# Optimization experiments

Measured on AMD Instinct MI355X. Metric: run time of the kernel, lower is better.

## Reference

```python
import math
import jax
import jax.numpy as jnp
from jax import lax
import numpy as np

D_MODEL = 4096
BATCH = 2
SEQ = 8192
DEPTH = 2

EPS = 1e-6
SSD_W = 2048
SSD_HEAD_DIM = 64
SSD_HEADS = SSD_W // SSD_HEAD_DIM
SSD_GROUPS = 8
SSD_STATE = 128
SSD_CONV = 4
SSD_CHUNK = 128
SSD_CONV_DIM = SSD_W + 2 * SSD_GROUPS * SSD_STATE
SWA_W = 1024
SWA_HEAD_DIM = 64
SWA_HEADS = SWA_W // SWA_HEAD_DIM
SWA_KV_HEADS = 4
WINDOW = 128
REL_BUCKETS = 32
REL_MAX_DIST = 128
GLA_W = 1024
GLA_HEADS = 4
GLA_DV = GLA_W // GLA_HEADS
GLA_DK = GLA_DV // 2
GLA_K_TOT = GLA_HEADS * GLA_DK
GLA_RANK = 16
GLA_TAU = 16.0
GLA_CHUNK = 64
D_MIX = SSD_W + SWA_W + GLA_W
D_FF = 11008
FFN_CONV = 3
SPLIT_SIZES = (SSD_W, SSD_CONV_DIM, SSD_HEADS,
               SWA_W, SWA_KV_HEADS * SWA_HEAD_DIM, SWA_KV_HEADS * SWA_HEAD_DIM,
               GLA_K_TOT, GLA_K_TOT, GLA_W, GLA_W, GLA_RANK)
D_IN = sum(SPLIT_SIZES)


def rmsnorm(x, w):
    xf = x.astype(jnp.float32)
    y = xf * lax.rsqrt(jnp.mean(xf * xf, axis=-1, keepdims=True) + EPS)
    return (y * w.astype(jnp.float32)).astype(x.dtype)


def causal_dwconv(x, w, b):
    K = w.shape[0]
    S = x.shape[1]
    xp = jnp.pad(x, ((0, 0), (K - 1, 0), (0, 0)))
    y = b
    for i in range(K):
        y = y + xp[:, i:i + S] * w[i]
    return y


def t5_bucket(dist):
    max_exact = REL_BUCKETS // 2
    d = jnp.maximum(dist.astype(jnp.float32), 1.0)
    large = max_exact + (jnp.log(d / max_exact) / math.log(REL_MAX_DIST / max_exact)
                         * (REL_BUCKETS - max_exact)).astype(jnp.int32)
    large = jnp.minimum(large, REL_BUCKETS - 1)
    return jnp.where(dist < max_exact, dist, large)


def t5_window_bias(rel_bias):
    qi = jnp.arange(WINDOW)[:, None]
    kj = jnp.arange(2 * WINDOW)[None, :]
    dist = jnp.clip(qi + WINDOW - kj, 0, WINDOW - 1)
    b = rel_bias[t5_bucket(dist)]
    b = jnp.transpose(b, (2, 0, 1))
    return b.reshape(SWA_KV_HEADS, SWA_HEADS // SWA_KV_HEADS, WINDOW, 2 * WINDOW).astype(jnp.float32)


def ssd_chunked(x, dt, A, Bm, Cm):
    b, s, h, p = x.shape
    g, n = Bm.shape[2], Bm.shape[3]
    r = h // g
    L = SSD_CHUNK
    c = s // L
    xd = (x * dt[..., None]).reshape(b, c, L, g, r, p)
    a_cs = jnp.cumsum((dt * A).reshape(b, c, L, g, r), axis=2)
    Bc = Bm.reshape(b, c, L, g, n)
    Cc = Cm.reshape(b, c, L, g, n)
    tril = jnp.tril(jnp.ones((L, L), bool))
    seg = a_cs[:, :, :, None] - a_cs[:, :, None, :]
    decay = jnp.exp(jnp.where(tril[:, :, None, None], seg, -jnp.inf))
    cb = jnp.einsum('bclgn,bcsgn->bclsg', Cc, Bc)
    y_diag = jnp.einsum('bclsgr,bcsgrp->bclgrp', cb[..., None] * decay, xd)
    decay_to_end = jnp.exp(a_cs[:, :, -1:] - a_cs)
    states = jnp.einsum('bcsgn,bcsgrp->bcgrpn', Bc, xd * decay_to_end[..., None])
    chunk_decay = jnp.exp(a_cs[:, :, -1])

    def step(hs, inp):
        st, dec = inp
        return hs * dec[..., None, None] + st, hs

    h0 = jnp.zeros((b, g, r, p, n), jnp.float32)
    _, prev = lax.scan(step, h0, (jnp.moveaxis(states, 1, 0), jnp.moveaxis(chunk_decay, 1, 0)))
    prev = jnp.moveaxis(prev, 0, 1)
    y_off = jnp.einsum('bclgn,bcgrpn->bclgrp', Cc, prev) * jnp.exp(a_cs)[..., None]
    return (y_diag + y_off).reshape(b, s, h, p)


def ssd_mixer(z, xbc, dt_raw, conv_w, conv_b, dt_bias, a_log, d_skip, norm_w):
    Bsz, S, _ = z.shape
    f32 = jnp.float32
    xbc = jax.nn.silu(causal_dwconv(xbc, conv_w, conv_b))
    xs, Bm, Cm = jnp.split(xbc, [SSD_W, SSD_W + SSD_GROUPS * SSD_STATE], axis=-1)
    xs = xs.astype(f32).reshape(Bsz, S, SSD_HEADS, SSD_HEAD_DIM)
    Bm = Bm.astype(f32).reshape(Bsz, S, SSD_GROUPS, SSD_STATE)
    Cm = Cm.astype(f32).reshape(Bsz, S, SSD_GROUPS, SSD_STATE)
    dt = jax.nn.softplus(dt_raw.astype(f32) + dt_bias.astype(f32))
    A = -jnp.exp(a_log.astype(f32))
    y = ssd_chunked(xs, dt, A, Bm, Cm) + xs * d_skip.astype(f32)[:, None]
    y = y.reshape(Bsz, S, SSD_W) * jax.nn.silu(z.astype(f32))
    yg = y.reshape(Bsz, S, SSD_GROUPS, SSD_W // SSD_GROUPS)
    yg = yg * lax.rsqrt(jnp.mean(yg * yg, axis=-1, keepdims=True) + EPS)
    return (yg.reshape(Bsz, S, SSD_W) * norm_w.astype(f32)).astype(z.dtype)


def swa_mixer(q, k, v, sinks, bias, norm_w):
    Bsz, S, _ = q.shape
    W = WINDOW
    nb = S // W
    G = SWA_HEADS // SWA_KV_HEADS
    f32 = jnp.float32
    qb = q.reshape(Bsz, nb, W, SWA_KV_HEADS, G, SWA_HEAD_DIM)
    k = k.reshape(Bsz, S, SWA_KV_HEADS, SWA_HEAD_DIM)
    v = v.reshape(Bsz, S, SWA_KV_HEADS, SWA_HEAD_DIM)

    def band(t):
        prev = jnp.pad(t, ((0, 0), (W, 0), (0, 0), (0, 0)))[:, :S]
        shp = (Bsz, nb, W, SWA_KV_HEADS, SWA_HEAD_DIM)
        return jnp.concatenate([prev.reshape(shp), t.reshape(shp)], axis=2)

    kb, vb = band(k), band(v)
    s = jnp.einsum('bnqhgd,bnkhd->bnhgqk', qb, kb).astype(f32) * (SWA_HEAD_DIM ** -0.5) + bias
    qi = jnp.arange(W)[:, None]
    kj = jnp.arange(2 * W)[None, :]
    dist = qi + W - kj
    valid = (dist >= 0) & (dist < W)
    valid_blk = jnp.where((jnp.arange(nb) == 0)[:, None, None], valid & (kj >= W), valid)
    s = jnp.where(valid_blk[None, :, None, None], s, -jnp.inf)
    sk = sinks.astype(f32).reshape(SWA_KV_HEADS, G)[None, None, :, :, None, None]
    m = jnp.maximum(jnp.max(s, axis=-1, keepdims=True), sk)
    p = jnp.exp(s - m)
    p = p / (jnp.sum(p, axis=-1, keepdims=True) + jnp.exp(sk - m))
    o = jnp.einsum('bnhgqk,bnkhd->bnqhgd', p.astype(v.dtype), vb).reshape(Bsz, S, SWA_W)
    return rmsnorm(o, norm_w)


def gla_mixer(q, k, v, g_out, g_lr, w_gate, b_gate, norm_w):
    Bsz, S, _ = q.shape
    L = GLA_CHUNK
    c = S // L
    f32 = jnp.float32
    log_a = jax.nn.log_sigmoid(g_lr.astype(f32) @ w_gate.astype(f32) + b_gate.astype(f32)) / GLA_TAU
    shp_k = (Bsz, c, L, GLA_HEADS, GLA_DK)
    q = q.astype(f32).reshape(shp_k) * (GLA_DK ** -0.5)
    k = k.astype(f32).reshape(shp_k)
    v = v.astype(f32).reshape(Bsz, c, L, GLA_HEADS, GLA_DV)
    b_cum = jnp.cumsum(log_a.reshape(shp_k), axis=2)
    q_dec = q * jnp.exp(b_cum)
    k_inv = k * jnp.exp(-b_cum)
    causal = jnp.tril(jnp.ones((L, L), bool))
    att = jnp.where(causal, jnp.einsum('bclhk,bcshk->bchls', q_dec, k_inv), 0.0)
    o = jnp.einsum('bchls,bcshv->bclhv', att, v)
    k_end = k * jnp.exp(b_cum[:, :, -1:] - b_cum)
    states = jnp.einsum('bcshk,bcshv->bchkv', k_end, v)
    decay = jnp.exp(b_cum[:, :, -1])

    def step(st_c, inp):
        st, dec = inp
        return st_c * dec[..., None] + st, st_c

    s0 = jnp.zeros((Bsz, GLA_HEADS, GLA_DK, GLA_DV), f32)
    _, prev = lax.scan(step, s0, (jnp.moveaxis(states, 1, 0), jnp.moveaxis(decay, 1, 0)))
    prev = jnp.moveaxis(prev, 0, 1)
    o = o + jnp.einsum('bclhk,bchkv->bclhv', q_dec, prev)
    o = o.reshape(Bsz, S, GLA_HEADS, GLA_DV)
    o = o * lax.rsqrt(jnp.mean(o * o, axis=-1, keepdims=True) + EPS) * norm_w.astype(f32)
    o = o.reshape(Bsz, S, GLA_W) * jax.nn.silu(g_out.astype(f32))
    return o.astype(g_out.dtype)


def setup_inputs(seed: int = 0) -> dict:
    key = jax.random.key(seed)
    ks = jax.random.split(key, 24)
    f32 = jnp.float32
    Ld = DEPTH

    def nrm(k, shape, scale):
        return jax.random.normal(k, shape, f32) * scale

    def gain(k, shape):
        return 1.0 + 0.02 * jax.random.normal(k, shape, f32)

    dt0 = jnp.exp(jax.random.uniform(ks[5], (Ld, SSD_HEADS), f32, math.log(1e-3), math.log(1e-1)))
    dt_bias = dt0 + jnp.log(-jnp.expm1(-dt0))
    a_log = jnp.log(jax.random.uniform(ks[6], (Ld, SSD_HEADS), f32, 1.0, 16.0))
    return {
        "x": nrm(ks[0], (BATCH, SEQ, D_MODEL), 1.0),
        "attn_norm": gain(ks[1], (Ld, D_MODEL)),
        "w_in": nrm(ks[2], (Ld, D_MODEL, D_IN), D_MODEL ** -0.5),
        "ssd_conv_w": nrm(ks[3], (Ld, SSD_CONV, SSD_CONV_DIM), SSD_CONV ** -0.5),
        "ssd_conv_b": nrm(ks[4], (Ld, SSD_CONV_DIM), 0.02),
        "ssd_dt_bias": dt_bias,
        "ssd_a_log": a_log,
        "ssd_d": 1.0 + 0.1 * jax.random.normal(ks[7], (Ld, SSD_HEADS), f32),
        "ssd_norm": gain(ks[8], (Ld, SSD_W)),
        "swa_sinks": nrm(ks[9], (Ld, SWA_HEADS), 1.0),
        "swa_norm": gain(ks[10], (Ld, SWA_W)),
        "gla_w_gate": nrm(ks[11], (Ld, GLA_RANK, GLA_K_TOT), GLA_RANK ** -0.5),
        "gla_b_gate": nrm(ks[12], (Ld, GLA_K_TOT), 0.5),
        "gla_norm": gain(ks[13], (Ld, GLA_DV)),
        "w_out": nrm(ks[14], (Ld, D_MIX, D_MODEL), D_MIX ** -0.5),
        "ffn_norm": gain(ks[15], (Ld, D_MODEL)),
        "w_gate": nrm(ks[16], (Ld, D_MODEL, D_FF), D_MODEL ** -0.5),
        "w_up": nrm(ks[17], (Ld, D_MODEL, D_FF), D_MODEL ** -0.5),
        "ffn_conv_w": nrm(ks[18], (Ld, FFN_CONV, D_FF), FFN_CONV ** -0.5),
        "ffn_conv_b": nrm(ks[19], (Ld, D_FF), 0.02),
        "w_down": nrm(ks[20], (Ld, D_FF, D_MODEL), D_FF ** -0.5),
        "rel_bias": nrm(ks[21], (REL_BUCKETS, SWA_HEADS), 0.5),
        "final_norm": gain(ks[22], (D_MODEL,)),
    }


def reference(x, attn_norm, w_in, ssd_conv_w, ssd_conv_b, ssd_dt_bias, ssd_a_log, ssd_d, ssd_norm,
              swa_sinks, swa_norm, gla_w_gate, gla_b_gate, gla_norm, w_out, ffn_norm, w_gate, w_up,
              ffn_conv_w, ffn_conv_b, w_down, rel_bias, final_norm):
    bias = t5_window_bias(rel_bias)
    split_at = [int(i) for i in np.cumsum(SPLIT_SIZES)[:-1]]
    for l in range(DEPTH):
        h = rmsnorm(x, attn_norm[l])
        proj = h @ w_in[l]
        (z, xbc, dt_raw, sq, sk, sv, gq, gk, gv, gg, glr) = jnp.split(proj, split_at, axis=-1)
        y_a = ssd_mixer(z, xbc, dt_raw, ssd_conv_w[l], ssd_conv_b[l], ssd_dt_bias[l],
                        ssd_a_log[l], ssd_d[l], ssd_norm[l])
        y_b = swa_mixer(sq, sk, sv, swa_sinks[l], bias, swa_norm[l])
        y_c = gla_mixer(gq, gk, gv, gg, glr, gla_w_gate[l], gla_b_gate[l], gla_norm[l])
        x = x + jnp.concatenate([y_a, y_b, y_c], axis=-1) @ w_out[l]
        h = rmsnorm(x, ffn_norm[l])
        gate = causal_dwconv(h @ w_gate[l], ffn_conv_w[l], ffn_conv_b[l])
        x = x + (jax.nn.silu(gate) * (h @ w_up[l])) @ w_down[l]
    return rmsnorm(x, final_norm)
```

## Files before the change

### kernel.hip

```cpp
#include <hip/hip_runtime.h>
#include <cstdio>
#include <cstdint>
namespace pg8 {
#define PG8_LAS __attribute__((address_space(3)))
typedef unsigned short bf16_t;
typedef short bf16x8 __attribute__((ext_vector_type(8)));
typedef float f32x4 __attribute__((ext_vector_type(4)));
typedef unsigned u32x4 __attribute__((ext_vector_type(4)));
constexpr int BM = 256, BK = 64, HALF = 128, HTB = HALF * BK * 2  , STAGE_BYTES = 8 * HTB, NXCD = 8, WGM = 8;

__host__ __device__ __forceinline__ int lds_byte(int r, int c) { const int st = (r >> 4) * 2 + (c >> 5), rr = r & 15, cc = c & 31, ob = rr * 64 + cc * 2; return st * 1024 + (ob ^ (((ob >> 9) & 1) << 5)); }
__host__ __device__ __forceinline__ void stage_rc(int b, int& R, int& C) { const int st = b / 1024, sb = b % 1024, swz = sb ^ (((sb >> 9) & 1) << 5); R = (st >> 1) * 16 + swz / 64; C = (st & 1) * 32 + (swz % 64) / 2; }
__host__ __device__ __forceinline__ int perm32(int rho) { const int n = rho >> 4, i = rho & 15; return 8 * (i >> 2) + 4 * n + (i & 3); }

struct Unit { int pm, pn; };
struct Gemm { const bf16_t* A; const bf16_t* Bt; int M, N, K; };

struct StaticOrder {
    int nM, nN, nwg, G, c;
    __host__ __device__ void init(int M, int N, int G_, int c_) { nM = M / BM; nN = N / BM; nwg = nM * nN; G = G_; c = c_; }
    __host__ __device__ bool next(int i, Unit& u) const {
        const long L = (long)i * G + c; if (L >= nwg) return false;
        int wgid = (int)L; { const int q = nwg / NXCD, r = nwg % NXCD, xcd = wgid % NXCD, off = wgid / NXCD; wgid = (xcd < r ? xcd * (q + 1) : r * (q + 1) + (xcd - r) * q) + off; }
        const int nig = WGM * nN, gid = wgid / nig, fm = gid * WGM, gsz = (nM - fm) < WGM ? (nM - fm) : WGM;
        u.pm = fm + ((wgid % nig) % gsz); u.pn = (wgid % nig) / gsz; return true;
    }
    __device__ __forceinline__ void a_ready(const Unit&) const {}
    __device__ __forceinline__ void done(const Unit&) const {}
};

typedef float f32x2c __attribute__((ext_vector_type(2)));
typedef __bf16 bf16x2c __attribute__((ext_vector_type(2)));
__device__ __forceinline__ unsigned cvt_pk_bf16(float lo, float hi) { const f32x2c v = {lo, hi}; return __builtin_bit_cast(unsigned, __builtin_convertvector(v, bf16x2c)); }

struct EpiBf16 {
    static constexpr bool PERM = true, AFTER_DRAIN = false;
    bf16_t* O; int ldc;
    __device__ __forceinline__ void operator()(const f32x4 (&acc)[2][2][4][2], const Unit& u, int wr, int wc, int fr, int fq) const {
        const int row0 = u.pm * BM + wr * 64 + fr; const int col0 = u.pn * BM + wc * 32 + 8 * fq;
#pragma unroll
        for (int ai = 0; ai < 2; ++ai)
#pragma unroll
            for (int m = 0; m < 4; ++m) { bf16_t* rowp = O + (size_t)(row0 + ai * HALF + m * 16) * ldc + col0;
#pragma unroll
                for (int bj = 0; bj < 2; ++bj) { const f32x4 v0 = acc[ai][bj][m][0], v1 = acc[ai][bj][m][1];
                    u32x4 w; w.x = cvt_pk_bf16(v0[0], v0[1]); w.y = cvt_pk_bf16(v0[2], v0[3]); w.z = cvt_pk_bf16(v1[0], v1[1]); w.w = cvt_pk_bf16(v1[2], v1[3]);
                    *(u32x4*)(rowp + bj * HALF) = w; } }
    }
};
template <int CTRL> __device__ __forceinline__ float dpp_old(float old, float v) { return __int_as_float(__builtin_amdgcn_update_dpp(__float_as_int(old), __float_as_int(v), CTRL, 0xf, 0xf, false)); }
struct EpiGateUp {
    static constexpr bool PERM = true, AFTER_DRAIN = false;
    bf16_t* ACT; const float* cw; const float* cb; float* HTG; float* HTU; float* HBG; int dff;
    __device__ __forceinline__ void operator()(const f32x4 (&acc)[2][2][4][2], const Unit& u, int wr, int wc, int fr, int fq) const {
        const int j0 = u.pn * 128 + wc * 32 + 8 * fq;
        float w0[8], w1[8], w2[8], bb[8];
#pragma unroll
        for (int h = 0; h < 2; ++h) { const f32x4 a = *(const f32x4*)(cw + j0 + 4 * h), b = *(const f32x4*)(cw + dff + j0 + 4 * h), c = *(const f32x4*)(cw + 2 * dff + j0 + 4 * h), d = *(const f32x4*)(cb + j0 + 4 * h);
#pragma unroll
            for (int e = 0; e < 4; ++e) { w0[4 * h + e] = a[e]; w1[4 * h + e] = b[e]; w2[4 * h + e] = c[e]; bb[4 * h + e] = d[e]; } }
#pragma unroll
        for (int ai = 0; ai < 2; ++ai) {
            const int rowb = u.pm * BM + ai * HALF + wr * 64; const size_t blk = (size_t)(rowb >> 6);
#pragma unroll
            for (int m = 0; m < 4; ++m) {
                const int row = rowb + 16 * m + fr; float o[8];
#pragma unroll
                for (int n = 0; n < 2; ++n)
#pragma unroll
                    for (int e = 0; e < 4; ++e) { const int k = 4 * n + e; const float g0 = acc[ai][0][m][n][e], up = acc[ai][1][m][n][e]; const float gp = m > 0 ? acc[ai][0][m > 0 ? m - 1 : 0][n][e] : 0.f;
                        const float g1 = dpp_old<0x111>(dpp_old<0x121>(0.f, gp), g0), g2 = dpp_old<0x112>(dpp_old<0x122>(0.f, gp), g0);
                        const float gc = bb[k] + w0[k] * g2 + w1[k] * g1 + w2[k] * g0; o[k] = gc * __builtin_amdgcn_rcpf(1.f + __expf(-gc)) * up; }
                u32x4 w; w.x = cvt_pk_bf16(o[0], o[1]); w.y = cvt_pk_bf16(o[2], o[3]); w.z = cvt_pk_bf16(o[4], o[5]); w.w = cvt_pk_bf16(o[6], o[7]);
                if (!(m == 0 && fr < 2)) *(u32x4*)(ACT + (size_t)row * dff + j0) = w;
                if (m == 0 && fr < 2) { float* pg = HTG + (blk * 2 + fr) * dff + j0; float* pu = HTU + (blk * 2 + fr) * dff + j0;
                    *(f32x4*)pg = acc[ai][0][0][0]; *(f32x4*)(pg + 4) = acc[ai][0][0][1]; *(f32x4*)pu = acc[ai][1][0][0]; *(f32x4*)(pu + 4) = acc[ai][1][0][1]; }
                if (m == 3 && fr >= 14) { float* pg = HBG + (blk * 2 + (fr - 14)) * dff + j0; *(f32x4*)pg = acc[ai][0][3][0]; *(f32x4*)(pg + 4) = acc[ai][0][3][1]; }
            }
        }
    }
};
struct EpiProjConv {
    static constexpr bool PERM = true, AFTER_DRAIN = false;
    bf16_t* O; int ldc; bf16_t* XBC; const float* cw; const float* cb; float* HT; float* HB;
    __device__ __forceinline__ void operator()(const f32x4 (&acc)[2][2][4][2], const Unit& u, int wr, int wc, int fr, int fq) const {
        if (u.pn < 8 || u.pn >= 24) {
            const int row0 = u.pm * BM + wr * 64 + fr; const int col0 = u.pn * BM + wc * 32 + 8 * fq;
#pragma unroll
            for (int ai = 0; ai < 2; ++ai)
#pragma unroll
                for (int m = 0; m < 4; ++m) { bf16_t* rowp = O + (size_t)(row0 + ai * HALF + m * 16) * ldc + col0;
#pragma unroll
                    for (int bj = 0; bj < 2; ++bj) { const f32x4 v0 = acc[ai][bj][m][0], v1 = acc[ai][bj][m][1];
                        u32x4 w; w.x = cvt_pk_bf16(v0[0], v0[1]); w.y = cvt_pk_bf16(v0[2], v0[3]); w.z = cvt_pk_bf16(v1[0], v1[1]); w.w = cvt_pk_bf16(v1[2], v1[3]);
                        *(u32x4*)(rowp + bj * HALF) = w; } }
            return;
        }
#pragma unroll
        for (int bj = 0; bj < 2; ++bj) {
            const int c0 = (u.pn - 8) * BM + bj * HALF + wc * 32 + 8 * fq;
            float wv[4][8], bb[8];
#pragma unroll
            for (int h = 0; h < 2; ++h) { const f32x4 d = *(const f32x4*)(cb + c0 + 4 * h);
#pragma unroll
                for (int e = 0; e < 4; ++e) bb[4 * h + e] = d[e];
#pragma unroll
                for (int i = 0; i < 4; ++i) { const f32x4 a = *(const f32x4*)(cw + i * 4096 + c0 + 4 * h);
// ... 243 lines not shown
};

__device__ __forceinline__ XcdBarrier xcd_barrier_post(unsigned* bar, volatile LAS unsigned* st) {
    XcdBarrier b; b.bar = bar; b.x = xb_xcc_id(); b.st = st;
    if (threadIdx.x == 0) (void)xb_add(&bar[XB_XCNT(b.x)], 1u);
    return b;
}
__device__ __forceinline__ void xcd_barrier_complete(unsigned* bar, unsigned x, unsigned& nloc, unsigned& nx) {
    const unsigned G = gridDim.x * gridDim.y * gridDim.z;
    unsigned sum, cnt, mine, sp = 0u;
    for (;;) {
        sum = 0u; cnt = 0u; mine = 0u;
#pragma unroll
        for (unsigned j = 0; j < 16; ++j) { const unsigned c = xb_ld(&bar[XB_XCNT(j)]); sum += c; cnt += (c > 0u) ? 1u : 0u; mine = (j == x) ? c : mine; }
        if (sum == G) break;
        __builtin_amdgcn_s_sleep(1);
        if ((++sp & 255u) == 0u) { if (xb_ld(&bar[XB_TMO])) break; if (sp > XB_SPIN_CAP) { atomicAdd(&bar[XB_TMO], 1u); break; } }
    }
    nloc = mine > 0u ? mine : 1u; nx = cnt > 0u ? cnt : 1u;
}

__device__ __forceinline__ void xcd_barrier(const XcdBarrier& b) {
    asm volatile("s_waitcnt vmcnt(0)" ::: "memory");
    __syncthreads();
    if (threadIdx.x == 0) {
        unsigned* bar = b.bar;
        __builtin_amdgcn_s_waitcnt(0);
        unsigned nloc = b.st[0], nx = b.st[1];
        if (nloc == 0u) { xcd_barrier_complete(bar, b.x, nloc, nx); b.st[0] = nloc; b.st[1] = nx; }
        const unsigned old = xb_add(&bar[XB_XSUB(b.x)], 1u);
        const unsigned gen = old / nloc;
        if (old + 1u == (gen + 1u) * nloc) {
            __builtin_amdgcn_fence(__ATOMIC_RELEASE, "agent");
            asm volatile("s_waitcnt vmcnt(0)" ::: "memory");
            const unsigned og = xb_add(&bar[XB_TOP], 1u);
            const unsigned tg = og / nx;
            if (og + 1u == (tg + 1u) * nx) xb_add(&bar[XB_TOPGEN], 1u);
            else XB_SPIN(xb_ld(&bar[XB_TOPGEN]) == tg, bar);
            __builtin_amdgcn_fence(__ATOMIC_ACQUIRE, "agent");
            xb_add(&bar[XB_XGEN(b.x)], 1u);
            asm volatile("s_waitcnt vmcnt(0)" ::: "memory");
        } else {
            XB_SPIN(xb_ld(&bar[XB_XGEN(b.x)]) == gen, bar);
            __builtin_amdgcn_fence(__ATOMIC_ACQUIRE, "agent");
            asm volatile("s_waitcnt vmcnt(0)" ::: "memory");
        }
    }
    __syncthreads();
}

struct Args { const float* in[N_IN]; float* out; unsigned char* ws; int ph_lo, ph_hi, li, pad; };
struct Ctx {
    LAS unsigned char* lds;
    int tid, lane, wave, G, bid;
    const float* const* in; float* out; unsigned char* ws;
};
__device__ const unsigned char T5_BUCKET[128] = {0, 1, 2, 3, 4, 5, 6, 7, 8, 9, 10, 11, 12, 13, 14, 15, 16, 16, 16, 17, 17, 18, 18, 18, 19, 19, 19, 20, 20, 20, 20, 21, 21, 21, 21, 22, 22, 22, 22, 22, 23, 23, 23, 23, 23, 23, 24, 24, 24, 24, 24, 24, 25, 25, 25, 25, 25, 25, 25, 26, 26, 26, 26, 26, 26, 26, 26, 27, 27, 27, 27, 27, 27, 27, 27, 27, 27, 28, 28, 28, 28, 28, 28, 28, 28, 28, 28, 29, 29, 29, 29, 29, 29, 29, 29, 29, 29, 29, 29, 30, 30, 30, 30, 30, 30, 30, 30, 30, 30, 30, 30, 30, 30, 31, 31, 31, 31, 31, 31, 31, 31, 31, 31, 31, 31, 31, 31, 31};

struct TItem { const float* src; bf16* dst; int N, K, nvalid; };
constexpr int CV_NITEMS = 32 * 86 * 3 + 32 * 32 + 86 * 32;
__device__ __forceinline__ TItem titem_decode(Ctx& C, int l, int it) {
    constexpr int I_IN = 32 * 86, I_OUT = 32 * 32, I_G = 32 * 86;
    TItem t; int r = it, kb, nb;
    if (r < I_IN) { kb = r / 86; nb = r % 86; t.N = DIN; t.K = DM; t.src = C.in[I_W_IN] + (size_t)l * DM * DIN; t.dst = (bf16*)(C.ws + WS_WIN) + (size_t)(128 * nb) * DM; }
    else if ((r -= I_IN) < I_OUT) { kb = r / 32; nb = r % 32; t.N = DM; t.K = DM; t.src = C.in[I_W_OUT] + (size_t)l * DM * DM; t.dst = (bf16*)(C.ws + WS_WOUT) + (size_t)(128 * nb) * DM; }
    else if ((r -= I_OUT) < I_G) { kb = r / 86; nb = r % 86; t.N = DFF; t.K = DM; t.src = C.in[I_W_GATE] + (size_t)l * DM * DFF; t.dst = (bf16*)(C.ws + WS_WGU) + (size_t)(256 * nb) * DM; }
    else if ((r -= I_G) < I_G) { kb = r / 86; nb = r % 86; t.N = DFF; t.K = DM; t.src = C.in[I_W_UP] + (size_t)l * DM * DFF; t.dst = (bf16*)(C.ws + WS_WGU) + (size_t)(256 * nb + 128) * DM; }
    else { r -= I_G; kb = r / 32; nb = r % 32; t.N = DM; t.K = DFF; t.src = C.in[I_W_DOWN] + (size_t)l * DFF * DM; t.dst = (bf16*)(C.ws + WS_WDN) + (size_t)(128 * nb) * DFF; }
    t.src += (size_t)(128 * kb) * t.N + 128 * nb; t.dst += 128 * kb;
    const int rem = t.N - 128 * nb; t.nvalid = rem >= 128 ? 128 : (rem > 0 ? rem : 0);
    return t;
}
__device__ __forceinline__ void titem_load(const TItem& t, f32x4 (&v)[8], int wave, int lane) {
    const bool nv = 4 * (lane & 31) < t.nvalid; const float* p = t.src + (size_t)(16 * wave + 2 * (lane >> 5)) * t.N + 4 * (lane & 31);
#pragma unroll
    for (int i = 0; i < 4; ++i) { v[2 * i] = nv ? *(const GAS f32x4*)(p + (size_t)(4 * i) * t.N) : (f32x4){0.f, 0.f, 0.f, 0.f}; v[2 * i + 1] = nv ? *(const GAS f32x4*)(p + (size_t)(4 * i + 1) * t.N) : (f32x4){0.f, 0.f, 0.f, 0.f}; }
}
__device__ __forceinline__ void titem_store(const TItem& t, const f32x4 (&v)[8], LAS unsigned* T, int tid, int wave, int lane) {
    __syncthreads();
    { const int kd = 8 * wave + (lane >> 5);
#pragma unroll
      for (int i = 0; i < 4; ++i)
#pragma unroll
          for (int e = 0; e < 4; ++e) T[(4 * (lane & 31) + e) * 65 + kd + 2 * i] = pg8::cvt_pk_bf16(v[2 * i][e], v[2 * i + 1][e]); }
    __syncthreads();
    const int ch = tid & 15;
#pragma unroll
    for (int ps = 0; ps < 4; ++ps) { const int n = 32 * ps + (tid >> 4); const LAS unsigned* s = T + n * 65 + 4 * ch;
        v4u o; o.x = s[0]; o.y = s[1]; o.z = s[2]; o.w = s[3];
        *(GAS v4u*)(t.dst + (size_t)n * t.K + 8 * ch) = o; }
}
__device__ __forceinline__ void convert_weights(Ctx& C, int l) {
    LAS unsigned* T = (LAS unsigned*)C.lds;
    int it = C.bid; if (it >= CV_NITEMS) return;
    TItem cur = titem_decode(C, l, it); f32x4 va[8], vb[8];
    titem_load(cur, va, C.wave, C.lane);
    for (;;) {
        int nx = it + C.G; TItem tn = cur; const bool hn = nx < CV_NITEMS;
        if (hn) { tn = titem_decode(C, l, nx); titem_load(tn, vb, C.wave, C.lane); }
        titem_store(cur, va, T, C.tid, C.wave, C.lane);
        if (!hn) break;
        nx += C.G; const bool hn2 = nx < CV_NITEMS; TItem t2 = tn;
        if (hn2) { t2 = titem_decode(C, l, nx); titem_load(t2, va, C.wave, C.lane); }
        titem_store(tn, vb, T, C.tid, C.wave, C.lane);
        if (!hn2) break;
        cur = t2; it = nx;
    }
    __syncthreads();
}
__device__ __forceinline__ void rmsnorm_row_bf16(const float* xrow, const float* w, bf16* orow, int lane) {
    const GAS f32x4* xr = (const GAS f32x4*)xrow + lane; const GAS f32x4* wr = (const GAS f32x4*)w + lane;
    f32x4 v[16]; float ss = 0.f;
#pragma unroll
    for (int j = 0; j < 16; ++j) { v[j] = xr[64 * j]; ss += (v[j].x * v[j].x + v[j].y * v[j].y) + (v[j].z * v[j].z + v[j].w * v[j].w); }
    const float rstd = 1.f / sqrtf(wave_sum(ss) * (1.f / DM) + EPS);
    GAS v2u* o8 = (GAS v2u*)orow + lane;
#pragma unroll
    for (int j = 0; j < 16; ++j) { const f32x4 g = wr[64 * j]; v2u o; o.x = pk2(v[j].x * rstd * g.x, v[j].y * rstd * g.y); o.y = pk2(v[j].z * rstd * g.z, v[j].w * rstd * g.w); o8[64 * j] = o; }
}
__device__ __forceinline__ void rmsnorm_phase(Ctx& C, const float* X, const float* w, bf16* H) {
    const int gw = C.bid * NWAVES + C.wave, NGW = C.G * NWAVES;
    for (int m = gw; m < M; m += NGW) rmsnorm_row_bf16(X + (size_t)m * DM, w, H + (size_t)m * DM, C.lane);
}
__device__ __forceinline__ void final_norm_phase(Ctx& C, float* X, const float* w) {
    const int gw = C.bid * NWAVES + C.wave, NGW = C.G * NWAVES;
    for (int m = gw; m < M; m += NGW) {
        GAS f32x4* xr = (GAS f32x4*)(X + (size_t)m * DM) + C.lane; const GAS f32x4* wr = (const GAS f32x4*)w + C.lane;
        f32x4 v[16]; float ss = 0.f;
#pragma unroll
        for (int j = 0; j < 16; ++j) { v[j] = xr[64 * j]; ss += (v[j].x * v[j].x + v[j].y * v[j].y) + (v[j].z * v[j].z + v[j].w * v[j].w); }
        const float rstd = 1.f / sqrtf(wave_sum(ss) * (1.f / DM) + EPS);
#pragma unroll
        for (int j = 0; j < 16; ++j) { const f32x4 g = wr[64 * j]; xr[64 * j] = v[j] * rstd * g; }
    }
}

typedef short bf16x8 __attribute__((ext_vector_type(8)));
typedef short s16x4 __attribute__((ext_vector_type(4)));
__device__ __forceinline__ f32x4 mfma16(bf16x8 a, bf16x8 b, f32x4 c) { return __builtin_amdgcn_mfma_f32_16x16x32_bf16(a, b, c, 0, 0, 0); }
__device__ __forceinline__ bf16x8 pack8(f32x4 lo, f32x4 hi) { v4u w; w.x = pg8::cvt_pk_bf16(lo.x, lo.y); w.y = pg8::cvt_pk_bf16(lo.z, lo.w); w.z = pg8::cvt_pk_bf16(hi.x, hi.y); w.w = pg8::cvt_pk_bf16(hi.z, hi.w); return __builtin_bit_cast(bf16x8, w); }
__device__ __forceinline__ bf16x8 gfrag(const bf16* Mx, size_t ld, int row0, int k0, int lane) { return *(const GAS bf16x8*)(Mx + (size_t)(row0 + (lane & 15)) * ld + k0 + 8 * (lane >> 4)); }
__device__ __forceinline__ bf16x8 trfrag(const LAS unsigned char* img, int stride, int r0, int r1, int col0, int lane) {
    const int q = (lane & 15) >> 2, p = lane & 3;
    const s16x4 a = __builtin_amdgcn_ds_read_tr16_b64_v4i16((LAS s16x4*)(img + (r0 + q) * stride + (col0 + 4 * p) * 2));
    const s16x4 b = __builtin_amdgcn_ds_read_tr16_b64_v4i16((LAS s16x4*)(img + (r1 + q) * stride + (col0 + 4 * p) * 2));
    return __builtin_shufflevector(a, b, 0, 1, 2, 3, 4, 5, 6, 7);
}
__device__ __forceinline__ float xsum4(float v) { v += __shfl_xor(v, 16); v += __shfl_xor(v, 32); return v; }
__device__ __forceinline__ float xmax4(float v) { v = fmaxf(v, __shfl_xor(v, 16)); v = fmaxf(v, __shfl_xor(v, 32)); return v; }

constexpr int SWA_VSTRIDE = 144;
constexpr int SWA_V_BYTES = 192 * SWA_VSTRIDE;
__device__ __forceinline__ void swa_unit_mfma(Ctx& C, int l, int unit) {
    const int b = unit >> 7, qb = unit & 127, q0 = qb * 64;
    const int tid = C.tid, lane = C.lane, w = C.wave, c = lane & 15, hq = lane >> 4;
    LAS unsigned char* Vimg = C.lds;
    LAS float* tb = (LAS float*)(C.lds + 30720);
    LAS float* ssqx = (LAS float*)(C.lds + 30720 + 12288);
    const bf16* PROJ = (const bf16*)(C.ws + WS_PROJ); float* OSWA = (float*)(C.ws + WS_OSWA); bf16* Y = (bf16*)(C.ws + WS_Y);
    const bf16* Pb = PROJ + (size_t)b * SEQ * DINP;
    __syncthreads();
    for (int i = tid; i < 16 * 192; i += NTHR) { const int hd = i / 192, x = i % 192, dist = x - 32; tb[i] = (dist >= 0 && dist < 128) ? C.in[I_REL_BIAS][T5_BUCKET[dist] * SWA_H + hd] : 0.f; }
    if (tid < 16 * 9) *(LAS v4u*)(Vimg + (192 + tid / 9) * SWA_VSTRIDE + 16 * (tid % 9)) = (v4u){0u, 0u, 0u, 0u};
    const int g = w >> 1, qhalf = w & 1;
    float ssq0 = 0.f, ssq1 = 0.f;
    for (int kvh = 0; kvh < 4; ++kvh) {
        const int head = kvh * 4 + g;
        __syncthreads();
#pragma unroll
        for (int it = 0; it < 3; ++it) { const int idx = tid + NTHR * it, j = idx >> 3, cg = idx & 7; int s = q0 - 128 + j; s = s < 0 ? 0 : s;
            const v4u v = *(const GAS v4u*)(Pb + (size_t)s * DINP + C_SV + kvh * 64 + 8 * cg); *(LAS v4u*)(Vimg + j * SWA_VSTRIDE + 16 * cg) = v; }
        __syncthreads();
        const float sink = C.in[I_SWA_SINKS][l * SWA_H + head];
#pragma nounroll
        for (int qt = 0; qt < 2; ++qt) {
            const int j0 = 32 * qhalf + 16 * qt;
            const bf16x8 qf0 = gfrag(Pb + C_SQ + head * 64, DINP, q0 + j0, 0, lane), qf1 = gfrag(Pb + C_SQ + head * 64, DINP, q0 + j0, 32, lane);
            f32x4 sacc[10];
#pragma unroll
            for (int kt = 0; kt < 10; ++kt) {
                int srow = q0 - 128 + j0 + 16 * kt + c; srow = srow < 0 ? 0 : srow; srow = srow > q0 + 63 ? q0 + 63 : srow;
                const bf16* kp = Pb + (size_t)srow * DINP + C_SK + kvh * 64 + 8 * hq;
                const bf16x8 k0 = *(const GAS bf16x8*)kp, k1 = *(const GAS bf16x8*)(kp + 32);
                f32x4 a = (f32x4){0.f, 0.f, 0.f, 0.f}; a = mfma16(k0, qf0, a); a = mfma16(k1, qf1, a); sacc[kt] = a;
            }
            float mx = sink;
#pragma unroll
            for (int kt = 0; kt < 10; ++kt)
#pragma unroll
                for (int r = 0; r < 4; ++r) { const int dist = c + 128 - 16 * kt - 4 * hq - r; const int s = q0 - 128 + j0 + 16 * kt + 4 * hq + r;
                    const bool valid = (dist >= 0) && (dist < 128) && (s >= 0);
                    const float sc = valid ? sacc[kt][r] * 0.125f + tb[head * 192 + dist + 32] : -1e30f;
                    sacc[kt][r] = sc; mx = fmaxf(mx, sc); }
            mx = xmax4(mx); float sum = 0.f;
#pragma unroll
            for (int kt = 0; kt < 10; ++kt)
#pragma unroll
                for (int r = 0; r < 4; ++r) { const float p = __expf(sacc[kt][r] - mx); sacc[kt][r] = p; sum += p; }
            sum = xsum4(sum); const float inv = 1.f / (sum + __expf(sink - mx));
            f32x4 oacc[4];
#pragma unroll
            for (int dt = 0; dt < 4; ++dt) oacc[dt] = (f32x4){0.f, 0.f, 0.f, 0.f};
#pragma unroll
            for (int ks = 0; ks < 5; ++ks) { const bf16x8 pf = pack8(sacc[2 * ks], sacc[2 * ks + 1]);
#pragma unroll
                for (int dt = 0; dt < 4; ++dt) oacc[dt] = mfma16(trfrag(Vimg, SWA_VSTRIDE, j0 + 32 * ks + 4 * hq, j0 + 32 * ks + 16 + 4 * hq, 16 * dt, lane), pf, oacc[dt]); }
            float sq = 0.f; float* op = OSWA + (size_t)(b * SEQ + q0 + j0 + c) * SWA_W + head * 64 + 4 * hq;
#pragma unroll
            for (int dt = 0; dt < 4; ++dt) { const f32x4 o = oacc[dt] * inv; sq += (o.x * o.x + o.y * o.y) + (o.z * o.z + o.w * o.w); *(GAS f32x4*)(op + 16 * dt) = o; }
            if (qt == 0) ssq0 += sq; else ssq1 += sq;
        }
    }
    ssq0 = xsum4(ssq0); ssq1 = xsum4(ssq1);
    if (hq == 0) { ssqx[w * 32 + c] = ssq0; ssqx[w * 32 + 16 + c] = ssq1; }
    asm volatile("s_waitcnt vmcnt(0)" ::: "memory");
    __syncthreads();
// ... 245 lines not shown
#pragma unroll
    for (int st = 0; st < 8; ++st) { f32x4 a = (f32x4){0.f, 0.f, 0.f, 0.f};
        if (st <= w) {
#pragma unroll
            for (int ks = 0; ks < 4; ++ks) a = mfma16(gfrag(XBC + row0 * SSD_CD + 2048 + g * 128, SSD_CD, 16 * st, 32 * ks, lane), cf[ks], a);
        }
        cb[st] = a; }
    __syncthreads();
    float* YT = (float*)(C.ws + WS_ST) + row * SSD_W + g * 256;
    float ssq = 0.f;
#pragma nounroll
    for (int hh = 0; hh < 4; ++hh) {
        v2u zz[4];
#pragma unroll
        for (int pt = 0; pt < 4; ++pt) zz[pt] = *(const GAS v2u*)(PROJ + row * DINP + C_Z + g * 256 + hh * 64 + 16 * pt + 4 * hq);
        const float acs_l = acs[tl * 4 + hh], el = __expf(acs_l);
        f32x4 ya[4];
#pragma unroll
        for (int pt = 0; pt < 4; ++pt) ya[pt] = (f32x4){0.f, 0.f, 0.f, 0.f};
#pragma unroll
        for (int ks = 0; ks < 4; ++ks)
#pragma unroll
            for (int pt = 0; pt < 4; ++pt) ya[pt] = mfma16(*(const LAS bf16x8*)(PVimg + (hh * 64 + 16 * pt + c) * BI_STRIDE + (32 * ks + 8 * hq) * 2), cf[ks], ya[pt]);
#pragma unroll
        for (int pt = 0; pt < 4; ++pt) ya[pt] = ya[pt] * el;
#pragma unroll
        for (int ks2 = 0; ks2 < 4; ++ks2) {
            if (2 * ks2 <= w) {
                f32x4 lm[2];
#pragma unroll
                for (int t2 = 0; t2 < 2; ++t2)
#pragma unroll
                    for (int r = 0; r < 4; ++r) { const int s = 32 * ks2 + 16 * t2 + 4 * hq + r; const float d = fminf(acs_l - acs[s * 4 + hh], 0.f);
                        lm[t2][r] = (s <= tl) ? cb[2 * ks2 + t2][r] * __expf(d) * dts[s * 4 + hh] : 0.f; }
                const bf16x8 pf = pack8(lm[0], lm[1]);
#pragma unroll
                for (int pt = 0; pt < 4; ++pt) ya[pt] = mfma16(trfrag(Ximg, XI_STRIDE, 32 * ks2 + 4 * hq, 32 * ks2 + 16 + 4 * hq, hh * 64 + 16 * pt, lane), pf, ya[pt]);
            }
        }
        const float Dh = C.in[I_SSD_D][l * SSD_H + 4 * g + hh];
#pragma unroll
        for (int pt = 0; pt < 4; ++pt) { const int col = hh * 64 + 16 * pt + 4 * hq; const v2u xw = *(const LAS v2u*)(Ximg + tl * XI_STRIDE + col * 2); const v2u z2 = zz[pt];
            f32x4 v; v.x = (ya[pt].x + Dh * bflo(xw.x)) * silu_f(bflo(z2.x)); v.y = (ya[pt].y + Dh * bfhi(xw.x)) * silu_f(bfhi(z2.x)); v.z = (ya[pt].z + Dh * bflo(xw.y)) * silu_f(bflo(z2.y)); v.w = (ya[pt].w + Dh * bfhi(xw.y)) * silu_f(bfhi(z2.y));
            *(GAS f32x4*)(YT + col) = v; ssq += (v.x * v.x + v.y * v.y) + (v.z * v.z + v.w * v.w); }
    }
    ssq = xsum4(ssq);
    const float rstd = 1.f / sqrtf(ssq * (1.f / 256.f) + EPS);
    const float* ssd_norm = C.in[I_SSD_NORM] + (size_t)l * SSD_W + g * 256;
    asm volatile("s_waitcnt vmcnt(0)" ::: "memory");
#pragma unroll 4
    for (int i = 0; i < 16; ++i) { const int col = 16 * i + 4 * hq; const f32x4 gn = *(const GAS f32x4*)(ssd_norm + col); const f32x4 v = *(const GAS f32x4*)(YT + col);
        v2u ow; ow.x = pk2(v.x * rstd * gn.x, v.y * rstd * gn.y); ow.y = pk2(v.z * rstd * gn.z, v.w * rstd * gn.w); *(GAS v2u*)(Y + row * DM + g * 256 + col) = ow; }
}

__device__ __forceinline__ void mix_c1_phase(Ctx& C, int l) {
    for (int u = C.bid; u < N_SSD_CU; u += C.G) ssd_c1_unit(C, u);
    for (int u = C.bid; u < N_GLA_CU; u += C.G) gla_c1_unit(C, u);
    for (int u = C.bid; u < N_SWA_UNITS; u += C.G) swa_unit_mfma(C, l, u);
}
__device__ __forceinline__ void mix_c3_phase(Ctx& C, int l) {
    for (int u = C.bid; u < N_SSD_CU; u += C.G) ssd_c3_unit(C, l, u);
    for (int u = C.bid; u < N_GLA_CU; u += C.G) gla_c3_unit(C, l, u);
}

__device__ __forceinline__ void act_fixup_phase(Ctx& C, int l) {
    bf16* ACT = (bf16*)(C.ws + WS_ACT); const float* HTG = (const float*)(C.ws + WS_HTG); const float* HTU = (const float*)(C.ws + WS_HTU); const float* HBG = (const float*)(C.ws + WS_HBG);
    const float* cw = C.in[I_FFN_CONV_W] + (size_t)l * 3 * DFF; const float* cb = C.in[I_FFN_CONV_B] + (size_t)l * DFF;
    constexpr int NC4 = DFF / 4, NIT = (M / 64) * 2 * NC4;
    for (int it = C.bid * NTHR + C.tid; it < NIT; it += C.G * NTHR) {
        const int c4 = it % NC4, ri = it / NC4, i = ri & 1, blk = ri >> 1, c0 = 4 * c4; const bool first = (blk % (SEQ / 64)) == 0;
        const f32x4 z4 = (f32x4){0.f, 0.f, 0.f, 0.f};
        const f32x4 g0 = *(const GAS f32x4*)(HTG + ((size_t)blk * 2 + i) * DFF + c0), up = *(const GAS f32x4*)(HTU + ((size_t)blk * 2 + i) * DFF + c0);
        const f32x4 pb1 = first ? z4 : *(const GAS f32x4*)(HBG + ((size_t)(blk - 1) * 2 + 1) * DFF + c0), pb0 = first ? z4 : *(const GAS f32x4*)(HBG + ((size_t)(blk - 1) * 2 + 0) * DFF + c0);
        const f32x4 g1 = i ? *(const GAS f32x4*)(HTG + ((size_t)blk * 2 + 0) * DFF + c0) : pb1, g2 = i ? pb1 : pb0;
        const f32x4 w0 = *(const GAS f32x4*)(cw + c0), w1 = *(const GAS f32x4*)(cw + DFF + c0), w2 = *(const GAS f32x4*)(cw + 2 * DFF + c0), bb = *(const GAS f32x4*)(cb + c0);
        f32x4 o;
#pragma unroll
        for (int e = 0; e < 4; ++e) { const float gc = bb[e] + w0[e] * g2[e] + w1[e] * g1[e] + w2[e] * g0[e]; o[e] = silu_f(gc) * up[e]; }
        v2u ow; ow.x = pk2(o.x, o.y); ow.y = pk2(o.z, o.w); *(GAS v2u*)(ACT + (size_t)(64 * blk + i) * DFF + c0) = ow;
    }
}

constexpr int PH_PER_LAYER = 11, PH_FINAL = DEPTH * PH_PER_LAYER, N_PHASES = PH_FINAL + 1;
#ifndef MK_ONE_LAUNCH
#define MK_ONE_LAUNCH 1
#endif
__global__ void __launch_bounds__(NTHR, 2) fwd_kernel(Args args) {
    extern __shared__ __attribute__((aligned(16))) unsigned char lds[];
    Ctx C;
    C.lds = (LAS unsigned char*)lds;
    C.tid = threadIdx.x; C.lane = C.tid & 63; C.wave = __builtin_amdgcn_readfirstlane(C.tid >> 6);
    C.G = gridDim.x; C.bid = blockIdx.x;
    C.in = args.in; C.out = args.out; C.ws = args.ws;
    volatile LAS unsigned* MISC = (volatile LAS unsigned*)(C.lds + MISC_OFF);
    for (int u = C.tid; u < (LDS_BYTES - MISC_OFF) / 4; u += NTHR) ((LAS unsigned*)(C.lds + MISC_OFF))[u] = 0u;
    __syncthreads();
    gu32* ctl = (gu32*)(args.ws + WS_CTL);
    XcdBarrier bar = xcd_barrier_post((unsigned*)(ctl + CW_BAR) + args.li * XCD_BAR_WORDS, MISC + 8);
    const int lo = args.ph_lo, hi = args.ph_hi;
#define IN(k) (lo <= (k) && (k) < hi)
#define SEAM(k) do { if (IN(k) && IN((k) + 1)) xcd_barrier(bar); } while (0)
    float* xres = args.out;
    bf16* H = (bf16*)(args.ws + WS_H);
#define LAYER_BODY(l) do { \
        const int pb = l * PH_PER_LAYER; \
        const float* xin = (l == 0) ? args.in[I_X] : (const float*)xres; \
        if (IN(pb + 0)) { convert_weights(C, l); rmsnorm_phase(C, xin, args.in[I_ATTN_NORM] + (size_t)l * DM, H); } \
        SEAM(pb + 0); \
        if (IN(pb + 1)) { \
            pg8::Gemm g{H, (const bf16*)(args.ws + WS_WIN), M, DINP, DM}; pg8::StaticOrder S; S.init(M, DINP, C.G, C.bid); \
            pg8::EpiProjConv E{(bf16*)(args.ws + WS_PROJ), DINP, (bf16*)(args.ws + WS_XBC), args.in[I_SSD_CONV_W] + (size_t)l * 4 * SSD_CD, args.in[I_SSD_CONV_B] + (size_t)l * SSD_CD, (float*)(args.ws + WS_XHT), (float*)(args.ws + WS_XHB)}; \
            pg8::gemm_phase<pg8::EpiProjConv, pg8::StaticOrder, true, true>(C.lds, g, S, E); \
        } \
        SEAM(pb + 1); \
        if (IN(pb + 2)) prep_phase(C, l); \
        SEAM(pb + 2); \
        if (IN(pb + 3)) mix_c1_phase(C, l); \
        SEAM(pb + 3); \
        if (IN(pb + 4)) scan_phase(C); \
        SEAM(pb + 4); \
        if (IN(pb + 5)) mix_c3_phase(C, l); \
        SEAM(pb + 5); \
        if (IN(pb + 6)) { \
            pg8::Gemm g{(const bf16*)(args.ws + WS_Y), (const bf16*)(args.ws + WS_WOUT), M, DM, DM}; pg8::StaticOrder S; S.init(M, DM, C.G, C.bid); \
            pg8::EpiRes E{xin, xres, DM}; \
            pg8::gemm_phase<pg8::EpiRes, pg8::StaticOrder, true, true>(C.lds, g, S, E); \
        } \
        SEAM(pb + 6); \
        if (IN(pb + 7)) rmsnorm_phase(C, xres, args.in[I_FFN_NORM] + (size_t)l * DM, H); \
        SEAM(pb + 7); \
        if (IN(pb + 8)) { \
            pg8::Gemm g{H, (const bf16*)(args.ws + WS_WGU), M, DGU, DM}; pg8::StaticOrder S; S.init(M, DGU, C.G, C.bid); \
            pg8::EpiGateUp E{(bf16*)(args.ws + WS_ACT), args.in[I_FFN_CONV_W] + (size_t)l * 3 * DFF, args.in[I_FFN_CONV_B] + (size_t)l * DFF, (float*)(args.ws + WS_HTG), (float*)(args.ws + WS_HTU), (float*)(args.ws + WS_HBG), DFF}; \
            pg8::gemm_phase<pg8::EpiGateUp, pg8::StaticOrder, true, true>(C.lds, g, S, E); \
        } \
        SEAM(pb + 8); \
        if (IN(pb + 9)) act_fixup_phase(C, l); \
        SEAM(pb + 9); \
        if (IN(pb + 10)) { \
            pg8::Gemm g{(const bf16*)(args.ws + WS_ACT), (const bf16*)(args.ws + WS_WDN), M, DM, DFF}; pg8::StaticOrder S; S.init(M, DM, C.G, C.bid); \
            pg8::EpiRes E{xres, xres, DM}; \
            pg8::gemm_phase<pg8::EpiRes, pg8::StaticOrder, true, true>(C.lds, g, S, E); \
        } \
        SEAM(pb + 10); \
     \
    } while (0)
    LAYER_BODY(0);
    LAYER_BODY(1);
#undef LAYER_BODY
    if (IN(PH_FINAL)) final_norm_phase(C, xres, args.in[I_FINAL_NORM]);
#undef IN
#undef SEAM
}

extern "C" void kernel_launch(void* const* d_in, const int* in_sizes, int n_in, void* d_out, int out_size, void* d_ws, size_t ws_size, hipStream_t stream) {
    static int grid = 0;
    if (grid == 0) {
        if (n_in != N_IN || out_size != M * DM || ws_size < WS_END) { fprintf(stderr, "kernel_launch: unexpected shapes (n_in %d, out %d, ws %zu < %zu)\n", n_in, out_size, ws_size, (size_t)WS_END); grid = -1; return; }
        int dev = 0, cus = 0, per_cu = 0;
        if (hipGetDevice(&dev) != hipSuccess || hipDeviceGetAttribute(&cus, hipDeviceAttributeMultiprocessorCount, dev) != hipSuccess) { grid = -1; return; }
        if (hipFuncSetAttribute((const void*)fwd_kernel, hipFuncAttributeMaxDynamicSharedMemorySize, LDS_BYTES) != hipSuccess) { fprintf(stderr, "kernel_launch: hipFuncSetAttribute failed\n"); grid = -1; return; }
        if (hipOccupancyMaxActiveBlocksPerMultiprocessor(&per_cu, (const void*)fwd_kernel, NTHR, LDS_BYTES) != hipSuccess || per_cu < 1) { fprintf(stderr, "kernel_launch: occupancy query says %d\n", per_cu); (void)hipGetLastError(); grid = -1; return; }
        grid = cus;
    }
    if (grid < 0) return;
    if (hipMemsetAsync((char*)d_ws + WS_CTL, 0, CTL_ZERO_BYTES, stream) != hipSuccess) return;
    Args a{};
    for (int i = 0; i < N_IN; ++i) a.in[i] = (const float*)d_in[i];
    a.out = (float*)d_out; a.ws = (unsigned char*)d_ws; a.pad = 0;
#if MK_ONE_LAUNCH
    a.ph_lo = 0; a.ph_hi = N_PHASES; a.li = 0;
    hipLaunchKernelGGL(fwd_kernel, dim3(grid), dim3(NTHR), LDS_BYTES, stream, a);
#else
    for (int p = 0; p < N_PHASES; ++p) { a.ph_lo = p; a.ph_hi = p + 1; a.li = p;
        hipLaunchKernelGGL(fwd_kernel, dim3(grid), dim3(NTHR), LDS_BYTES, stream, a); }
#endif
}
```

Before: 12.05 ms.

## Swizzle weight-transpose LDS, process two rows per norm iteration, tune down-proj grouping

The weight-conversion transpose now XOR-swizzles its LDS write and read indices, aiming to reduce bank conflicts in the bf16 transpose staging. The RMSNorm and final-norm phases each handle two rows per wave iteration, issuing both rows' loads before the reductions so more memory traffic is in flight. The down-projection GEMM uses a separate group-M width (4 instead of 8) for its tile ordering, which changes L2 reuse. The two-row loop roughly doubles register use in the norm phases, and the swizzle must map write and read positions consistently to stay correct.

```diff
diff --git a/kernel.hip b/kernel.hip
--- a/kernel.hip
+++ b/kernel.hip
@@ -17,12 +17,12 @@
 struct Gemm { const bf16_t* A; const bf16_t* Bt; int M, N, K; };
 
 struct StaticOrder {
-    int nM, nN, nwg, G, c;
-    __host__ __device__ void init(int M, int N, int G_, int c_) { nM = M / BM; nN = N / BM; nwg = nM * nN; G = G_; c = c_; }
+    int nM, nN, nwg, G, c, wgm;
+    __host__ __device__ void init(int M, int N, int G_, int c_, int wgm_ = WGM) { nM = M / BM; nN = N / BM; nwg = nM * nN; G = G_; c = c_; wgm = wgm_; }
     __host__ __device__ bool next(int i, Unit& u) const {
         const long L = (long)i * G + c; if (L >= nwg) return false;
         int wgid = (int)L; { const int q = nwg / NXCD, r = nwg % NXCD, xcd = wgid % NXCD, off = wgid / NXCD; wgid = (xcd < r ? xcd * (q + 1) : r * (q + 1) + (xcd - r) * q) + off; }
-        const int nig = WGM * nN, gid = wgid / nig, fm = gid * WGM, gsz = (nM - fm) < WGM ? (nM - fm) : WGM;
+        const int nig = wgm * nN, gid = wgid / nig, fm = gid * wgm, gsz = (nM - fm) < wgm ? (nM - fm) : wgm;
         u.pm = fm + ((wgid % nig) % gsz); u.pn = (wgid % nig) / gsz; return true;
     }
     __device__ __forceinline__ void a_ready(const Unit&) const {}
@@ -432,12 +432,12 @@
 #pragma unroll
       for (int i = 0; i < 4; ++i)
 #pragma unroll
-          for (int e = 0; e < 4; ++e) T[(4 * (lane & 31) + e) * 65 + kd + 2 * i] = pg8::cvt_pk_bf16(v[2 * i][e], v[2 * i + 1][e]); }
+          for (int e = 0; e < 4; ++e) T[(4 * (lane & 31) + e) * 65 + ((kd + 2 * i) ^ ((lane & 31) >> 3))] = pg8::cvt_pk_bf16(v[2 * i][e], v[2 * i + 1][e]); }
     __syncthreads();
     const int ch = tid & 15;
 #pragma unroll
     for (int ps = 0; ps < 4; ++ps) { const int n = 32 * ps + (tid >> 4); const LAS unsigned* s = T + n * 65 + 4 * ch;
-        v4u o; o.x = s[0]; o.y = s[1]; o.z = s[2]; o.w = s[3];
+        v4u o; o.x = s[0 ^ ps]; o.y = s[1 ^ ps]; o.z = s[2 ^ ps]; o.w = s[3 ^ ps];
         *(GAS v4u*)(t.dst + (size_t)n * t.K + 8 * ch) = o; }
 }
 __device__ __forceinline__ void convert_weights(Ctx& C, int l) {
@@ -458,30 +458,42 @@
     }
     __syncthreads();
 }
-__device__ __forceinline__ void rmsnorm_row_bf16(const float* xrow, const float* w, bf16* orow, int lane) {
-    const GAS f32x4* xr = (const GAS f32x4*)xrow + lane; const GAS f32x4* wr = (const GAS f32x4*)w + lane;
-    f32x4 v[16]; float ss = 0.f;
-#pragma unroll
-    for (int j = 0; j < 16; ++j) { v[j] = xr[64 * j]; ss += (v[j].x * v[j].x + v[j].y * v[j].y) + (v[j].z * v[j].z + v[j].w * v[j].w); }
-    const float rstd = 1.f / sqrtf(wave_sum(ss) * (1.f / DM) + EPS);
-    GAS v2u* o8 = (GAS v2u*)orow + lane;
-#pragma unroll
-    for (int j = 0; j < 16; ++j) { const f32x4 g = wr[64 * j]; v2u o; o.x = pk2(v[j].x * rstd * g.x, v[j].y * rstd * g.y); o.y = pk2(v[j].z * rstd * g.z, v[j].w * rstd * g.w); o8[64 * j] = o; }
-}
+__device__ __forceinline__ float row_ssq(const f32x4 (&v)[16]) { float ss = 0.f;
+#pragma unroll
+    for (int j = 0; j < 16; ++j) ss += (v[j].x * v[j].x + v[j].y * v[j].y) + (v[j].z * v[j].z + v[j].w * v[j].w);
+    return ss; }
 __device__ __forceinline__ void rmsnorm_phase(Ctx& C, const float* X, const float* w, bf16* H) {
-    const int gw = C.bid * NWAVES + C.wave, NGW = C.G * NWAVES;
-    for (int m = gw; m < M; m += NGW) rmsnorm_row_bf16(X + (size_t)m * DM, w, H + (size_t)m * DM, C.lane);
+    const int gw = C.bid * NWAVES + C.wave, NGW = C.G * NWAVES, lane = C.lane;
+    const GAS f32x4* wr = (const GAS f32x4*)w + lane;
+    for (int m = gw; m < M; m += 2 * NGW) {
+        const int m2 = m + NGW; const bool h2 = m2 < M;
+        const GAS f32x4* x0 = (const GAS f32x4*)(X + (size_t)m * DM) + lane; const GAS f32x4* x1 = (const GAS f32x4*)(X + (size_t)(h2 ? m2 : m) * DM) + lane;
+        f32x4 v0[16], v1[16];
+#pragma unroll
+        for (int j = 0; j < 16; ++j) v0[j] = x0[64 * j];
+#pragma unroll
+        for (int j = 0; j < 16; ++j) v1[j] = x1[64 * j];
+        const float r0 = 1.f / sqrtf(wave_sum(row_ssq(v0)) * (1.f / DM) + EPS), r1 = 1.f / sqrtf(wave_sum(row_ssq(v1)) * (1.f / DM) + EPS);
+        GAS v2u* o0 = (GAS v2u*)(H + (size_t)m * DM) + lane; GAS v2u* o1 = (GAS v2u*)(H + (size_t)m2 * DM) + lane;
+#pragma unroll
+        for (int j = 0; j < 16; ++j) { const f32x4 g = wr[64 * j]; v2u o; o.x = pk2(v0[j].x * r0 * g.x, v0[j].y * r0 * g.y); o.y = pk2(v0[j].z * r0 * g.z, v0[j].w * r0 * g.w); o0[64 * j] = o;
+            if (h2) { v2u p; p.x = pk2(v1[j].x * r1 * g.x, v1[j].y * r1 * g.y); p.y = pk2(v1[j].z * r1 * g.z, v1[j].w * r1 * g.w); o1[64 * j] = p; } }
+    }
 }
 __device__ __forceinline__ void final_norm_phase(Ctx& C, float* X, const float* w) {
-    const int gw = C.bid * NWAVES + C.wave, NGW = C.G * NWAVES;
-    for (int m = gw; m < M; m += NGW) {
-        GAS f32x4* xr = (GAS f32x4*)(X + (size_t)m * DM) + C.lane; const GAS f32x4* wr = (const GAS f32x4*)w + C.lane;
-        f32x4 v[16]; float ss = 0.f;
-#pragma unroll
-        for (int j = 0; j < 16; ++j) { v[j] = xr[64 * j]; ss += (v[j].x * v[j].x + v[j].y * v[j].y) + (v[j].z * v[j].z + v[j].w * v[j].w); }
-        const float rstd = 1.f / sqrtf(wave_sum(ss) * (1.f / DM) + EPS);
-#pragma unroll
-        for (int j = 0; j < 16; ++j) { const f32x4 g = wr[64 * j]; xr[64 * j] = v[j] * rstd * g; }
+    const int gw = C.bid * NWAVES + C.wave, NGW = C.G * NWAVES, lane = C.lane;
+    const GAS f32x4* wr = (const GAS f32x4*)w + lane;
+    for (int m = gw; m < M; m += 2 * NGW) {
+        const int m2 = m + NGW; const bool h2 = m2 < M;
+        GAS f32x4* x0 = (GAS f32x4*)(X + (size_t)m * DM) + lane; GAS f32x4* x1 = (GAS f32x4*)(X + (size_t)(h2 ? m2 : m) * DM) + lane;
+        f32x4 v0[16], v1[16];
+#pragma unroll
+        for (int j = 0; j < 16; ++j) v0[j] = x0[64 * j];
+#pragma unroll
+        for (int j = 0; j < 16; ++j) v1[j] = x1[64 * j];
+        const float r0 = 1.f / sqrtf(wave_sum(row_ssq(v0)) * (1.f / DM) + EPS), r1 = 1.f / sqrtf(wave_sum(row_ssq(v1)) * (1.f / DM) + EPS);
+#pragma unroll
+        for (int j = 0; j < 16; ++j) { const f32x4 g = wr[64 * j]; x0[64 * j] = v0[j] * r0 * g; if (h2) x1[64 * j] = v1[j] * r1 * g; }
     }
 }
 
@@ -893,6 +905,9 @@
 }
 
 constexpr int PH_PER_LAYER = 11, PH_FINAL = DEPTH * PH_PER_LAYER, N_PHASES = PH_FINAL + 1;
+#ifndef WGM_DOWN
+#define WGM_DOWN 4
+#endif
 #ifndef MK_ONE_LAUNCH
 #define MK_ONE_LAUNCH 1
 #endif
@@ -949,7 +964,7 @@
         if (IN(pb + 9)) act_fixup_phase(C, l); \
         SEAM(pb + 9); \
         if (IN(pb + 10)) { \
-            pg8::Gemm g{(const bf16*)(args.ws + WS_ACT), (const bf16*)(args.ws + WS_WDN), M, DM, DFF}; pg8::StaticOrder S; S.init(M, DM, C.G, C.bid); \
+            pg8::Gemm g{(const bf16*)(args.ws + WS_ACT), (const bf16*)(args.ws + WS_WDN), M, DM, DFF}; pg8::StaticOrder S; S.init(M, DM, C.G, C.bid, WGM_DOWN); \
             pg8::EpiRes E{xres, xres, DM}; \
             pg8::gemm_phase<pg8::EpiRes, pg8::StaticOrder, true, true>(C.lds, g, S, E); \
         } \
```

Result: no change. 11.96 ms (-0.7%).
